# Optimization experiments

Hardware: AMD Instinct MI355X
Metric: run time of the kernel (lower is better)

## Reference

```python
"""One inference step of a hybrid decoder layer stack (DEPTH layers) serving a prompt group and a sample group with the same weights.

Each layer:
  mod = SiLU(c) @ w_ada + b_ada -> shift1, scale1, gate1, shift2, scale2, gate2 (per sequence)
  u = RMSNorm(x) * (1 + scale1) + shift1
  one combined input projection u @ w_in, columns partitioned into:
    short-conv branch A: B_a, C_a, h_a (each D_CONV_A)
    Mamba-2 branch B: z (D_INNER), xBC (D_XBC), dt (N_HEADS)
    branch gates: g_a, g_b (each D_MODEL)
  A: y_a = (B_a * conv3(C_a * h_a)) @ w_a_out                       (depthwise causal width-3 conv)
  B: xBC -> causal depthwise conv4 + SiLU -> x, B, C; chunked SSD scan (per-token exact);
     y = (ssd + D*x) * SiLU(z) -> group RMSNorm -> @ w_b_out
  x = x + gate1 * ((sigmoid(g_a) * y_a + sigmoid(g_b) * y_b) @ w_o)
  x = x + gate2 * (relu(RMSNorm(x) * (1 + scale2) + shift2) @ w_mlp1)^2 @ w_mlp2
Final RMSNorm.

Inputs:
  x_prompt (BATCH, SEQ, D_MODEL), x_sample (DEC_BATCH, DEC_SEQ, D_MODEL)
  c_prompt (BATCH, D_MODEL), c_sample (DEC_BATCH, D_MODEL)
  state_shortconv (DEPTH, DEC_BATCH, K_A-1, D_CONV_A)   last 2 conv-input rows of branch A
  state_ssm_conv  (DEPTH, DEC_BATCH, K_B-1, D_XBC)      last 3 pre-conv xBC rows of branch B
  state_ssm       (DEPTH, DEC_BATCH, N_HEADS, HEAD_DIM, D_STATE)  SSD recurrent state
  weights with a leading DEPTH axis, norm_f_g (D_MODEL,)
Output tuple:
  (y_prompt (BATCH, SEQ, D_MODEL), y_sample (DEC_BATCH, DEC_SEQ, D_MODEL),
   new_shortconv_prompt (DEPTH, BATCH, K_A-1, D_CONV_A), new_ssm_conv_prompt (DEPTH, BATCH, K_B-1, D_XBC),
   new_ssm_prompt (DEPTH, BATCH, N_HEADS, HEAD_DIM, D_STATE),
   new_shortconv_sample (DEPTH, DEC_BATCH, K_A-1, D_CONV_A), new_ssm_conv_sample (DEPTH, DEC_BATCH, K_B-1, D_XBC),
   new_ssm_sample (DEPTH, DEC_BATCH, N_HEADS, HEAD_DIM, D_STATE))
"""
import math
import jax, jax.numpy as jnp
from jax import lax
import numpy as np

D_MODEL = 1024
BATCH = 8
SEQ = 2048
DEPTH = 1
DEC_BATCH = 128
DEC_SEQ = 1

D_CONV_A = D_MODEL
K_A = 3
EXPAND = 2
D_INNER = EXPAND * D_MODEL
HEAD_DIM = 64
N_HEADS = D_INNER // HEAD_DIM
N_GROUPS = 4
HEADS_PER_GROUP = N_HEADS // N_GROUPS
D_STATE = 128
K_B = 4
CHUNK = 128
D_XBC = D_INNER + 2 * N_GROUPS * D_STATE
D_FF = 4 * D_MODEL
EPS = 1e-6

_SECTION_WIDTHS = [D_CONV_A, D_CONV_A, D_CONV_A, D_INNER, D_XBC, N_HEADS, D_MODEL, D_MODEL]
SPLIT_POINTS = [int(v) for v in np.cumsum(_SECTION_WIDTHS)[:-1]]
D_IN_PROJ = int(sum(_SECTION_WIDTHS))


def rmsnorm(x, g):
    xf = x.astype(jnp.float32)
    ms = jnp.mean(xf * xf, axis=-1, keepdims=True)
    return (xf * lax.rsqrt(ms + EPS) * g.astype(jnp.float32)).astype(x.dtype)


def group_rmsnorm(y, g):
    b, L, d = y.shape
    yf = y.astype(jnp.float32).reshape(b, L, N_GROUPS, d // N_GROUPS)
    ms = jnp.mean(yf * yf, axis=-1, keepdims=True)
    yn = (yf * lax.rsqrt(ms + EPS)).reshape(b, L, d)
    return (yn * g.astype(jnp.float32)).astype(y.dtype)


def causal_conv(u, prev, w, bias=None):
    K = w.shape[0]
    L = u.shape[1]
    full = jnp.concatenate([prev.astype(u.dtype), u], axis=1)
    out = full[:, 0:L] * w[0]
    for k in range(1, K):
        out = out + full[:, k:k + L] * w[k]
    if bias is not None:
        out = out + bias
    return out, full[:, L:]


def ssd(xh, dt, a, bm, cm, h0):
    b, L = xh.shape[0], xh.shape[1]
    q = min(CHUNK, L)
    nc = -(-L // q)
    pad = nc * q - L
    f32 = jnp.float32
    if pad:
        padt = lambda t: jnp.pad(t, [(0, 0), (0, pad)] + [(0, 0)] * (t.ndim - 2))
        xh, dt, bm, cm = padt(xh), padt(dt), padt(bm), padt(cm)
    G, R, P, N = N_GROUPS, HEADS_PER_GROUP, HEAD_DIM, D_STATE
    x = xh.reshape(b, nc, q, G, R, P).astype(f32)
    dtc = dt.reshape(b, nc, q, G, R)
    B = bm.reshape(b, nc, q, G, N).astype(f32)
    C = cm.reshape(b, nc, q, G, N).astype(f32)
    acs = jnp.cumsum(dtc * a.reshape(G, R), axis=2)
    acs_t = jnp.moveaxis(acs, 2, -1)
    seg = acs_t[..., :, None] - acs_t[..., None, :]
    causal = jnp.tril(jnp.ones((q, q), dtype=bool))
    lmat = jnp.exp(jnp.where(causal, seg, -jnp.inf))
    cb = jnp.einsum('bcqgn,bcsgn->bcgqs', C, B)
    wts = cb[:, :, :, None] * lmat * jnp.moveaxis(dtc, 2, -1)[..., None, :]
    y_diag = jnp.einsum('bcgrqs,bcsgrp->bcqgrp', wts, x)
    decay_end = jnp.exp(acs[:, :, -1:] - acs) * dtc
    states = jnp.einsum('bcsgn,bcsgr,bcsgrp->bcgrpn', B, decay_end, x)
    chunk_decay = jnp.exp(acs[:, :, -1])

    def step(h, inp):
        dec, st = inp
        return dec[..., None, None] * h + st, h

    h_last, h_in = lax.scan(step, h0.reshape(b, G, R, P, N).astype(f32),
                            (jnp.moveaxis(chunk_decay, 1, 0), jnp.moveaxis(states, 1, 0)))
    y_off = jnp.einsum('bcqgn,bcqgr,cbgrpn->bcqgrp', C, jnp.exp(acs), h_in)
    y = (y_diag + y_off).reshape(b, nc * q, N_HEADS, P)[:, :L]
    return y, h_last.reshape(b, N_HEADS, P, N)


def layer(x, c, st_a, st_bconv, st_ssm, w_ada, b_ada, norm1_g, w_in, conv_a_w, w_a_out,
          conv_b_w, conv_b_b, dt_bias, a_log, d_skip, ssm_norm_g, w_b_out, w_o,
          norm2_g, w_mlp1, w_mlp2):
    b_, L = x.shape[0], x.shape[1]
    mod = jax.nn.silu(c) @ w_ada + b_ada
    sh1, sc1, g1, sh2, sc2, g2 = jnp.split(mod[:, None, :], 6, axis=-1)
    u = rmsnorm(x, norm1_g) * (1 + sc1) + sh1
    proj = u @ w_in
    bgate, cgate, hval, z, xbc, dt_raw, ga, gb = jnp.split(proj, SPLIT_POINTS, axis=-1)
    conv_out, new_a = causal_conv(cgate * hval, st_a, conv_a_w)
    y_a = (bgate * conv_out) @ w_a_out
    xbc_c, new_bconv = causal_conv(xbc, st_bconv, conv_b_w, conv_b_b)
    xbc_c = jax.nn.silu(xbc_c)
    xs, bm, cm = jnp.split(xbc_c, [D_INNER, D_INNER + N_GROUPS * D_STATE], axis=-1)
    dt = jax.nn.softplus(dt_raw.astype(jnp.float32) + dt_bias.astype(jnp.float32))
    a = -jnp.exp(a_log.astype(jnp.float32))
    xh = xs.reshape(b_, L, N_HEADS, HEAD_DIM)
    y_s, new_ssm = ssd(xh, dt, a, bm.reshape(b_, L, N_GROUPS, D_STATE),
                       cm.reshape(b_, L, N_GROUPS, D_STATE), st_ssm)
    y_s = y_s + d_skip.astype(jnp.float32)[:, None] * xh.astype(jnp.float32)
    y_s = y_s.reshape(b_, L, D_INNER).astype(x.dtype) * jax.nn.silu(z)
    y_b = group_rmsnorm(y_s, ssm_norm_g) @ w_b_out
    merged = jax.nn.sigmoid(ga) * y_a + jax.nn.sigmoid(gb) * y_b
    x = x + g1 * (merged @ w_o)
    u2 = rmsnorm(x, norm2_g) * (1 + sc2) + sh2
    hmid = jnp.square(jax.nn.relu(u2 @ w_mlp1))
    x = x + g2 * (hmid @ w_mlp2)
    return x, new_a.astype(st_a.dtype), new_bconv.astype(st_bconv.dtype), new_ssm.astype(st_ssm.dtype)


def setup_inputs(seed: int = 0) -> dict:
    key = jax.random.key(seed)
    ks = jax.random.split(key, 32)
    f32 = jnp.float32

    def nrm(k, shape, scale):
        return jax.random.normal(k, shape, f32) * scale

    Ld = DEPTH
    dt0 = jnp.exp(jax.random.uniform(ks[10], (Ld, N_HEADS), f32, math.log(1e-3), math.log(1e-1)))
    return {
        'x_prompt': nrm(ks[0], (BATCH, SEQ, D_MODEL), 1.0),
        'x_sample': nrm(ks[1], (DEC_BATCH, DEC_SEQ, D_MODEL), 1.0),
        'c_prompt': nrm(ks[2], (BATCH, D_MODEL), 1.0),
        'c_sample': nrm(ks[3], (DEC_BATCH, D_MODEL), 1.0),
        'state_shortconv': nrm(ks[4], (Ld, DEC_BATCH, K_A - 1, D_CONV_A), 1.0),
        'state_ssm_conv': nrm(ks[5], (Ld, DEC_BATCH, K_B - 1, D_XBC), 1.0),
        'state_ssm': nrm(ks[6], (Ld, DEC_BATCH, N_HEADS, HEAD_DIM, D_STATE), 0.5),
        'w_ada': nrm(ks[7], (Ld, D_MODEL, 6 * D_MODEL), 0.5 * D_MODEL ** -0.5),
        'b_ada': nrm(ks[8], (Ld, 6 * D_MODEL), 0.02),
        'norm1_g': 1.0 + nrm(ks[9], (Ld, D_MODEL), 0.05),
        'w_in': nrm(ks[11], (Ld, D_MODEL, D_IN_PROJ), D_MODEL ** -0.5),
        'conv_a_w': nrm(ks[12], (Ld, K_A, D_CONV_A), K_A ** -0.5),
        'w_a_out': nrm(ks[13], (Ld, D_CONV_A, D_MODEL), D_CONV_A ** -0.5),
        'conv_b_w': nrm(ks[14], (Ld, K_B, D_XBC), K_B ** -0.5),
        'conv_b_b': nrm(ks[15], (Ld, D_XBC), 0.02),
        'dt_bias': dt0 + jnp.log(-jnp.expm1(-dt0)),
        'a_log': jnp.log(jax.random.uniform(ks[16], (Ld, N_HEADS), f32, 1.0, 16.0)),
        'd_skip': 1.0 + nrm(ks[17], (Ld, N_HEADS), 0.1),
        'ssm_norm_g': 1.0 + nrm(ks[18], (Ld, D_INNER), 0.05),
        'w_b_out': nrm(ks[19], (Ld, D_INNER, D_MODEL), D_INNER ** -0.5),
        'w_o': nrm(ks[20], (Ld, D_MODEL, D_MODEL), D_MODEL ** -0.5),
        'norm2_g': 1.0 + nrm(ks[21], (Ld, D_MODEL), 0.05),
        'w_mlp1': nrm(ks[22], (Ld, D_MODEL, D_FF), D_MODEL ** -0.5),
        'w_mlp2': nrm(ks[23], (Ld, D_FF, D_MODEL), D_FF ** -0.5),
        'norm_f_g': 1.0 + nrm(ks[24], (D_MODEL,), 0.05),
    }


def reference(x_prompt, x_sample, c_prompt, c_sample, state_shortconv, state_ssm_conv, state_ssm,
              w_ada, b_ada, norm1_g, w_in, conv_a_w, w_a_out, conv_b_w, conv_b_b, dt_bias, a_log,
              d_skip, ssm_norm_g, w_b_out, w_o, norm2_g, w_mlp1, w_mlp2, norm_f_g):
    yp, ys = x_prompt, x_sample
    bp = x_prompt.shape[0]
    pa, pbc, ps, sa, sbc, ss = [], [], [], [], [], []
    for l in range(DEPTH):
        lw = (w_ada[l], b_ada[l], norm1_g[l], w_in[l], conv_a_w[l], w_a_out[l], conv_b_w[l],
              conv_b_b[l], dt_bias[l], a_log[l], d_skip[l], ssm_norm_g[l], w_b_out[l], w_o[l],
              norm2_g[l], w_mlp1[l], w_mlp2[l])
        z_a = jnp.zeros((bp, K_A - 1, D_CONV_A), state_shortconv.dtype)
        z_bc = jnp.zeros((bp, K_B - 1, D_XBC), state_ssm_conv.dtype)
        z_s = jnp.zeros((bp, N_HEADS, HEAD_DIM, D_STATE), state_ssm.dtype)
        yp, na, nbc, ns = layer(yp, c_prompt, z_a, z_bc, z_s, *lw)
        pa.append(na); pbc.append(nbc); ps.append(ns)
        ys, na, nbc, ns = layer(ys, c_sample, state_shortconv[l], state_ssm_conv[l], state_ssm[l], *lw)
        sa.append(na); sbc.append(nbc); ss.append(ns)
    y_prompt = rmsnorm(yp, norm_f_g)
    y_sample = rmsnorm(ys, norm_f_g)
    return (y_prompt, y_sample, jnp.stack(pa), jnp.stack(pbc), jnp.stack(ps),
            jnp.stack(sa), jnp.stack(sbc), jnp.stack(ss))
```

## Files before the change

### kernel.hip

```cpp
#include <hip/hip_runtime.h>
#include <hip/hip_cooperative_groups.h>
#include <cstdio>
#include <cstdint>
namespace cg = cooperative_groups;
#define PROBE_EW 0
#define PROBE_CONV 0
#define PROBE_SSD 0
#define PROBE_SYNC 0
#define GSYNC() do { xcd_barrier(xb); if (PROBE_SYNC) xcd_barrier(xb); } while (0)

#define LAS __attribute__((address_space(3)))
typedef unsigned short bf16_t;
typedef short bf16x8 __attribute__((ext_vector_type(8)));
typedef short bf16x4 __attribute__((ext_vector_type(4)));
typedef float f32x4 __attribute__((ext_vector_type(4)));
typedef float f32x2 __attribute__((ext_vector_type(2)));
typedef unsigned u32x4 __attribute__((ext_vector_type(4)));
typedef unsigned u32x2 __attribute__((ext_vector_type(2)));

constexpr int D = 1024, NBP = 8, SEQ = 2048, MP = NBP * SEQ, NBS = 128, MTOT = MP + NBS, MPAD = 16640;
constexpr int DINP = 10496, DINNER = 2048, DXBC = 3072, NH = 32, HD = 64, DS = 128, DFF = 4096, DIN = 10272;
constexpr float EPS = 1e-6f;
constexpr size_t O_YP = 0, O_YS = 16777216, O_SCP = 16908288, O_SBP = 16924672, O_SSP = 16998400, O_SCS = 19095552, O_SBS = 19357696, O_SSS = 20537344;
constexpr size_t S1 = (size_t)MPAD * 1024 * 2;
// ... 5 lines not shown

struct Params {
    const float* in[25];
    float* out;
    unsigned char* ws;
};
enum { I_XP = 0, I_XS, I_CP, I_CS, I_STA, I_STB, I_STS, I_WADA, I_BADA, I_N1G, I_WIN, I_CAW, I_WAOUT, I_CBW, I_CBB, I_DTB, I_ALOG, I_DSKIP, I_SNG, I_WBOUT, I_WO, I_N2G, I_W1, I_W2, I_NFG };

__device__ __forceinline__ unsigned cvt_pk_bf16(float lo, float hi) { unsigned r; asm volatile("v_cvt_pk_bf16_f32 %0, %1, %2" : "=v"(r) : "v"(lo), "v"(hi)); return r; }
__device__ __forceinline__ bf16_t f2bf(float f) { unsigned u = __float_as_uint(f); u += 0x7FFFu + ((u >> 16) & 1u); return (bf16_t)(u >> 16); }
__device__ __forceinline__ float bf2f(bf16_t b) { return __uint_as_float(((unsigned)b) << 16); }
__device__ __forceinline__ float bflo(unsigned u) { return __uint_as_float(u << 16); }
__device__ __forceinline__ float bfhi(unsigned u) { return __uint_as_float(u & 0xffff0000u); }
__device__ __forceinline__ float sigmoidf_(float x) { return __builtin_amdgcn_rcpf(1.f + __expf(-x)); }
__device__ __forceinline__ float siluf_(float x) { return x * sigmoidf_(x); }
__device__ __forceinline__ float wave_sum(float v) {
#pragma unroll
    for (int o = 1; o < 64; o <<= 1) v += __shfl_xor(v, o);
    return v;
}


#define XB_TMO      128
#define XB_XCNT(j)  (256  + 64 * (j))
#define XB_XSUB(j)  (1280 + 64 * (j))
#define XB_XGEN(j)  (2304 + 64 * (j))
#define XB_TOP      3328
#define XB_TOPGEN   3392
#define XCD_BAR_WORDS 3456
#define XB_SPIN_CAP (1u << 18)
// ... 61 lines not shown
struct StaticOrder {
    int nM, nN, nwg, G, c;
    __host__ __device__ void init(int M, int N, int G_, int c_) { nM = M / BM; nN = N / BM; nwg = nM * nN; G = G_; c = c_; }
    __host__ __device__ bool next(int i, Unit& u) const {
        const long L = (long)i * G + c; if (L >= nwg) return false;
        int wgid = (int)L; { const int q = nwg / NXCD, r = nwg % NXCD, xcd = wgid % NXCD, off = wgid / NXCD; wgid = (xcd < r ? xcd * (q + 1) : r * (q + 1) + (xcd - r) * q) + off; }
        const int nig = WGM * nN, gid = wgid / nig, fm = gid * WGM, gsz = (nM - fm) < WGM ? (nM - fm) : WGM;
        u.pm = fm + ((wgid % nig) % gsz); u.pn = (wgid % nig) / gsz; return true;
    }
    __device__ __forceinline__ void a_ready(const Unit&) const {}
    __device__ __forceinline__ void done(const Unit&) const {}
};

template <class Epi, class Sched, bool ALIGN_EPI = false, bool SP2 = false>
__device__ __forceinline__ void gemm_phase(PG8_LAS unsigned char* lds, const Gemm g, const Sched& S, const Epi& E) {
    const int tid = threadIdx.x, wid = __builtin_amdgcn_readfirstlane(tid >> 6), lane = tid & 63, wr = wid >> 2, wc = wid & 3, fr = lane & 15, fq = lane >> 4;
    const int K = g.K, nt = K / BK;
    unsigned voffA[2], voffB[2];
#pragma unroll
    for (int i = 0; i < 2; ++i) { int R, C; stage_rc(tid * 16 + i * 8192, R, C); const int Rb = Epi::PERM ? ((R & ~31) + perm32(R & 31)) : R;
        voffA[i] = (unsigned)(R * K + C) * 2u; voffB[i] = (unsigned)(Rb * K + C) * 2u; }
    const size_t kstep = (size_t)(BK * 2);
    const size_t hstep = (size_t)HALF * K * 2;
    const size_t tstep = 2 * hstep;
    const unsigned ldsw = (unsigned)wid * 1024u;
    const int aoff = lds_byte(wr * 64 + fr, fq * 8), boff = lds_byte(wc * 32 + fr, fq * 8);
#define PG8_SA(b, h) (((b) * 2 + (h)) * HTB)
#define PG8_SB(b, h) ((4 + (b) * 2 + (h)) * HTB)
#define PG8_STAGE(bufoff, gbase, voff) do { _Pragma("unroll") for (int _i = 0; _i < 2; ++_i) \
        __builtin_amdgcn_global_load_lds((const unsigned*)((const char*)(gbase) + (voff)[_i]), (PG8_LAS unsigned*)(lds + (bufoff) + ldsw + _i * 8192), 16, 0, 0); } while (0)
#define PG8_LDA(dst, b, h) do { _Pragma("unroll") for (int m = 0; m < 4; ++m) _Pragma("unroll") for (int k = 0; k < 2; ++k) dst[m][k] = *(const PG8_LAS bf16x8*)(lds + PG8_SA(b, h) + aoff + m * 2048 + k * 1024); } while (0)
// ... 191 lines not shown
                    const float* src = xp ? (row < MP ? xp + (size_t)row * D : xs + (size_t)(row - MP) * D) : X1 + (size_t)row * D;
                    const float* gr = gate + (size_t)seq * 6144;
#pragma unroll
                    for (int bj = 0; bj < 2; ++bj)
#pragma unroll
                        for (int n = 0; n < 2; ++n) { const int c = col0 + bj * 128 + n * 16;
                            *(f32x4*)(X1 + (size_t)row * D + c) = *(const f32x4*)(src + c) + *(const f32x4*)(gr + c) * acc[ai][bj][m][n]; }
                } }
    }
};


template <int KS, class Epi>
__device__ __forceinline__ void skinny_gemm(LAS unsigned char* lds, const bf16_t* A, const bf16_t* Bt, int N, int K, const Epi& E) {
    constexpr int RT = 8 / KS;
    const int tid = threadIdx.x, lane = tid & 63, w = __builtin_amdgcn_readfirstlane(tid >> 6), fr = lane & 15, fq = lane >> 4;
    const int nitems = (N / 16) * KS, klen = K / KS;
    LAS f32x4* red = (LAS f32x4*)lds;
    for (int it = blockIdx.x; it < nitems; it += gridDim.x) {
        const int ct = it / KS, rg = it % KS, rt = rg * RT + (w % RT), kq = w / RT;
        const bf16_t* ap = A + (size_t)(16 * rt + fr) * K + kq * klen + fq * 8;
        const bf16_t* bp = Bt + (size_t)(16 * ct + fr) * K + kq * klen + fq * 8;
        f32x4 acc0 = (f32x4){0.f, 0.f, 0.f, 0.f}, acc1 = acc0;
        for (int k = 0; k < klen; k += 256) {
            bf16x8 a[8], b[8];
#pragma unroll
            for (int j = 0; j < 8; ++j) { a[j] = *(const bf16x8*)(ap + k + 32 * j); b[j] = *(const bf16x8*)(bp + k + 32 * j); }
#pragma unroll
            for (int j = 0; j < 8; j += 2) { acc0 = __builtin_amdgcn_mfma_f32_16x16x32_bf16(b[j], a[j], acc0, 0, 0, 0); acc1 = __builtin_amdgcn_mfma_f32_16x16x32_bf16(b[j + 1], a[j + 1], acc1, 0, 0, 0); }
        }
        f32x4 acc = acc0 + acc1;
        if (KS > 1) {
            if (kq > 0) red[w * 64 + lane] = acc;
            __syncthreads();
            if (kq == 0) {
#pragma unroll
                for (int q = 1; q < KS; ++q) acc = acc + red[(w + q * RT) * 64 + lane];
                E(16 * rt + fr, 16 * ct + 4 * fq, acc);
            }
            __syncthreads();
        } else E(16 * rt + fr, 16 * ct + 4 * fq, acc);
    }
}
__device__ __forceinline__ f32x4 cv4(const u32x2 u) { return (f32x4){bflo(u.x), bfhi(u.x), bflo(u.y), bfhi(u.y)}; }
__device__ __forceinline__ u32x2 pack4(const f32x4 v) { u32x2 o; o.x = cvt_pk_bf16(v[0], v[1]); o.y = cvt_pk_bf16(v[2], v[3]); return o; }
template <int MODE> struct SkGate {
    bf16_t* O; const bf16_t* G; const bf16_t* Y; int ldc;
    __device__ __forceinline__ void operator()(int r, int c, f32x4 v) const {
        const size_t off = (size_t)(MP + r) * ldc + c;
        if (MODE == 2) {
#pragma unroll
            for (int j = 0; j < 4; ++j) { const float a = fmaxf(v[j], 0.f); v[j] = a * a; }
        } else {
            const f32x4 g = cv4(*(const u32x2*)(G + off));
#pragma unroll
            for (int j = 0; j < 4; ++j) v[j] *= sigmoidf_(g[j]);
            if (MODE == 1) v = v + cv4(*(const u32x2*)(Y + off));
        }
        *(u32x2*)(O + off) = pack4(v);
// ... 58 lines not shown
}

__device__ __forceinline__ void rownorm_mod(const float* xrow, const float* g, const float* sc, const float* sh, bf16_t* orow, int lane) {
    f32x4 v[4]; float s = 0.f;
#pragma unroll
    for (int j = 0; j < 4; ++j) { v[j] = ((const f32x4*)xrow)[lane + 64 * j]; s += (v[j][0] * v[j][0] + v[j][1] * v[j][1]) + (v[j][2] * v[j][2] + v[j][3] * v[j][3]); }
    const float rstd = rsqrtf(wave_sum(s) * (1.f / D) + EPS);
#pragma unroll
    for (int j = 0; j < 4; ++j) { const int i4 = lane + 64 * j;
        const f32x4 gg = ((const f32x4*)g)[i4], scv = ((const f32x4*)sc)[i4], shv = ((const f32x4*)sh)[i4];
        const f32x4 o = v[j] * rstd * gg * (scv + 1.f) + shv;
        u32x2 w; w.x = cvt_pk_bf16(o[0], o[1]); w.y = cvt_pk_bf16(o[2], o[3]);
        ((u32x2*)orow)[i4] = w; }
}
__device__ __forceinline__ void phase_rownorm(const Params& p, const float* xp, const float* xs, const float* gvec, int sc_off, int sh_off, bf16_t* U) {
    const int lane = threadIdx.x & 63, gw = blockIdx.x * 8 + (threadIdx.x >> 6), NW = gridDim.x * 8;
    const float* mod = (const float*)(p.ws + OFF_MOD);
    for (int row = gw; row < MTOT; row += NW) {
        const int seq = row < MP ? (row >> 11) : (NBP + row - MP);
        const float* xrow = row < MP ? xp + (size_t)row * D : xs + (size_t)(row - MP) * D;
        rownorm_mod(xrow, gvec, mod + (size_t)seq * 6144 + sc_off, mod + (size_t)seq * 6144 + sh_off, U + (size_t)row * D, lane);
    }
}
__device__ __forceinline__ void phase_final(const Params& p) {
    const int lane = threadIdx.x & 63, gw = blockIdx.x * 8 + (threadIdx.x >> 6), NW = gridDim.x * 8;
    const float* X = (const float*)(p.ws + OFF_X1); const float* g = p.in[I_NFG];
    for (int row = gw; row < MTOT; row += NW) {
        const float* xrow = X + (size_t)row * D;
        float* orow = row < MP ? p.out + O_YP + (size_t)row * D : p.out + O_YS + (size_t)(row - MP) * D;
        f32x4 v[4]; float s = 0.f;
#pragma unroll
        for (int j = 0; j < 4; ++j) { v[j] = ((const f32x4*)xrow)[lane + 64 * j]; s += (v[j][0] * v[j][0] + v[j][1] * v[j][1]) + (v[j][2] * v[j][2] + v[j][3] * v[j][3]); }
        const float rstd = rsqrtf(wave_sum(s) * (1.f / D) + EPS);
#pragma unroll
        for (int j = 0; j < 4; ++j) ((f32x4*)orow)[lane + 64 * j] = v[j] * rstd * ((const f32x4*)g)[lane + 64 * j];
    }
}

struct F8 { f32x4 a, b; };
__device__ __forceinline__ F8 ld8bf(const bf16_t* p) { const u32x4 u = *(const u32x4*)p; F8 r; r.a = (f32x4){bflo(u.x), bfhi(u.x), bflo(u.y), bfhi(u.y)}; r.b = (f32x4){bflo(u.z), bfhi(u.z), bflo(u.w), bfhi(u.w)}; return r; }
// ... 76 lines not shown
        for (int i = 0; i < 8; ++i) { const int idx = tid + 512 * i, r = idx >> 5, hh = idx & 31;
            DTP[(size_t)(t0 + r) * 32 + hh] = t1[r * 33 + hh]; ACS[(size_t)(t0 + r) * 32 + hh] = t2[r * 33 + hh]; }
        __syncthreads();
    }
}

constexpr int RS = 272, RX = 144;
constexpr int L_C = 0, L_B = 34816, L_X = 69632, L_XW = 88064, L_H = 106496, L_ACS = 123904, L_DT = 124416;
__device__ __forceinline__ bf16x8 tr_frag(LAS unsigned char* base, int rstride, int k0, int c0, int lane) {
    const int i = lane & 15, g = lane >> 4, q = i >> 2, pp = i & 3;
    LAS unsigned char* a = base + (k0 + 8 * g + q) * rstride + (c0 + 4 * pp) * 2;
    const bf16x4 lo = __builtin_amdgcn_ds_read_tr16_b64_v4i16((LAS bf16x4*)a);
    const bf16x4 hi = __builtin_amdgcn_ds_read_tr16_b64_v4i16((LAS bf16x4*)(a + 4 * rstride));
    return (bf16x8){lo[0], lo[1], lo[2], lo[3], hi[0], hi[1], hi[2], hi[3]};
}
__device__ __forceinline__ void ssd_prompt_unit(const Params& p, LAS unsigned char* lds, int b, int h) {
    unsigned char* ws = p.ws;
    const bf16_t* XC = (const bf16_t*)(ws + OFF_XBCC); const bf16_t* Z = (const bf16_t*)(ws + OFF_Z);
    const float* DTP = (const float*)(ws + OFF_DTP); const float* ACS = (const float*)(ws + OFF_ACS);
    bf16_t* YG = (bf16_t*)(ws + OFF_YG); float* SSQ = (float*)(ws + OFF_SSQ);
    const int tid = threadIdx.x, lane = tid & 63, w = __builtin_amdgcn_readfirstlane(tid >> 6), fr = lane & 15, fq = lane >> 4, g = h >> 3;
    const float Dh = p.in[I_DSKIP][h];
    LAS float* sAcs = (LAS float*)(lds + L_ACS); LAS float* sDt = (LAS float*)(lds + L_DT);
    f32x4 hacc[4];
#pragma unroll
    for (int i = 0; i < 4; ++i) hacc[i] = (f32x4){0.f, 0.f, 0.f, 0.f};
    const int hpt = w & 3, hnb = (w >> 2) * 4;
    for (int c = 0; c < SEQ / 128; ++c) {
        const int t0 = b * SEQ + c * 128;
        u32x4 rc[4], rb[4], rx[2]; float wv[2];
        { const int ch = tid & 15, row = tid >> 4;
#pragma unroll
          for (int i = 0; i < 4; ++i) { const bf16_t* src = XC + (size_t)(t0 + row + 32 * i) * 3072; rb[i] = *(const u32x4*)(src + 2048 + g * 128 + ch * 8); rc[i] = *(const u32x4*)(src + 2560 + g * 128 + ch * 8); } }
        const float acs_last = ACS[(size_t)(t0 + 127) * 32 + h];
        { const int ch = tid & 7, row = tid >> 3;
#pragma unroll
          for (int i = 0; i < 2; ++i) { const int r = t0 + row + 64 * i; rx[i] = *(const u32x4*)(XC + (size_t)r * 3072 + h * 64 + ch * 8);
              wv[i] = __expf(acs_last - ACS[(size_t)r * 32 + h]) * DTP[(size_t)r * 32 + h]; } }
        float my_acs = 0.f, my_dt = 0.f;
        if (tid < 128) { my_acs = ACS[(size_t)(t0 + tid) * 32 + h]; my_dt = DTP[(size_t)(t0 + tid) * 32 + h]; }
        __syncthreads();
#pragma unroll
        for (int i = 0; i < 4; ++i) { u32x2 o; o.x = cvt_pk_bf16(hacc[i][0], hacc[i][1]); o.y = cvt_pk_bf16(hacc[i][2], hacc[i][3]);
            *(LAS u32x2*)(lds + L_H + (16 * hpt + fr) * RS + (16 * (hnb + i) + 4 * fq) * 2) = o; }
        { const int ch = tid & 15, row = tid >> 4;
#pragma unroll
          for (int i = 0; i < 4; ++i) { *(LAS u32x4*)(lds + L_B + (row + 32 * i) * RS + ch * 16) = rb[i]; *(LAS u32x4*)(lds + L_C + (row + 32 * i) * RS + ch * 16) = rc[i]; } }
        { const int ch = tid & 7, row = tid >> 3;
#pragma unroll
          for (int i = 0; i < 2; ++i) { *(LAS u32x4*)(lds + L_X + (row + 64 * i) * RX + ch * 16) = rx[i];
              const float s = wv[i]; u32x4 o;
              o.x = cvt_pk_bf16(bflo(rx[i].x) * s, bfhi(rx[i].x) * s); o.y = cvt_pk_bf16(bflo(rx[i].y) * s, bfhi(rx[i].y) * s);
              o.z = cvt_pk_bf16(bflo(rx[i].z) * s, bfhi(rx[i].z) * s); o.w = cvt_pk_bf16(bflo(rx[i].w) * s, bfhi(rx[i].w) * s);
              *(LAS u32x4*)(lds + L_XW + (row + 64 * i) * RX + ch * 16) = o; } }
        if (tid < 128) { sAcs[tid] = my_acs; sDt[tid] = my_dt; }
        __syncthreads();
        const int qrow = 16 * w + fr;
        bf16x8 cf[4];
#pragma unroll
        for (int kk = 0; kk < 4; ++kk) cf[kk] = *(const LAS bf16x8*)(lds + L_C + qrow * RS + (kk * 32 + fq * 8) * 2);
        f32x4 yacc[4];
#pragma unroll
        for (int i = 0; i < 4; ++i) yacc[i] = (f32x4){0.f, 0.f, 0.f, 0.f};
        const float acs_q = sAcs[qrow];
        if (c > 0) {
#pragma unroll
            for (int pt = 0; pt < 4; ++pt)
#pragma unroll
                for (int kk = 0; kk < 4; ++kk) { const bf16x8 hf = *(const LAS bf16x8*)(lds + L_H + (16 * pt + fr) * RS + (kk * 32 + fq * 8) * 2);
                    yacc[pt] = __builtin_amdgcn_mfma_f32_16x16x32_bf16(hf, cf[kk], yacc[pt], 0, 0, 0); }
            const float eq = __expf(acs_q);
#pragma unroll
            for (int pt = 0; pt < 4; ++pt) yacc[pt] = yacc[pt] * eq;
        }
#pragma unroll
        for (int st = 0; st < 8; ++st) {
            f32x4 sacc = (f32x4){0.f, 0.f, 0.f, 0.f};
#pragma unroll
            for (int kk = 0; kk < 4; ++kk) { const bf16x8 bfr = *(const LAS bf16x8*)(lds + L_B + (16 * st + fr) * RS + (kk * 32 + fq * 8) * 2);
                sacc = __builtin_amdgcn_mfma_f32_16x16x32_bf16(bfr, cf[kk], sacc, 0, 0, 0); }
            const int s0 = 16 * st + 4 * fq;
            const f32x4 as = *(const LAS f32x4*)(sAcs + s0), ds = *(const LAS f32x4*)(sDt + s0);
            float pv[4];
#pragma unroll
            for (int j = 0; j < 4; ++j) pv[j] = (s0 + j <= qrow) ? sacc[j] * __expf(acs_q - as[j]) * ds[j] : 0.f;
            u32x2 o; o.x = cvt_pk_bf16(pv[0], pv[1]); o.y = cvt_pk_bf16(pv[2], pv[3]);
            *(LAS u32x2*)(lds + L_C + qrow * RS + s0 * 2) = o;
        }
#pragma unroll
        for (int kk = 0; kk < 4; ++kk) { const bf16x8 pf = *(const LAS bf16x8*)(lds + L_C + qrow * RS + (kk * 32 + fq * 8) * 2);
#pragma unroll
            for (int pt = 0; pt < 4; ++pt) { const bf16x8 xf = tr_frag(lds + L_X, RX, kk * 32, 16 * pt, lane);
                yacc[pt] = __builtin_amdgcn_mfma_f32_16x16x32_bf16(xf, pf, yacc[pt], 0, 0, 0); } }
        { float ss = 0.f; const size_t trow = (size_t)(t0 + qrow);
#pragma unroll
          for (int pt = 0; pt < 4; ++pt) { const int pc = 16 * pt + 4 * fq;
              const u32x2 xv = *(const LAS u32x2*)(lds + L_X + qrow * RX + pc * 2);
              const u32x2 zv = *(const u32x2*)(Z + trow * 2048 + h * 64 + pc);
              const float x0 = bflo(xv.x), x1 = bfhi(xv.x), x2 = bflo(xv.y), x3 = bfhi(xv.y);
              const float g0 = (yacc[pt][0] + Dh * x0) * siluf_(bflo(zv.x)), g1 = (yacc[pt][1] + Dh * x1) * siluf_(bfhi(zv.x));
              const float g2 = (yacc[pt][2] + Dh * x2) * siluf_(bflo(zv.y)), g3 = (yacc[pt][3] + Dh * x3) * siluf_(bfhi(zv.y));
              ss += (g0 * g0 + g1 * g1) + (g2 * g2 + g3 * g3);
              u32x2 o; o.x = cvt_pk_bf16(g0, g1); o.y = cvt_pk_bf16(g2, g3);
              *(u32x2*)(YG + trow * 2048 + h * 64 + pc) = o; }
          ss += __shfl_xor(ss, 16); ss += __shfl_xor(ss, 32);
          if (fq == 0) SSQ[trow * 32 + h] = ss; }
        { const float dec = __expf(acs_last);
#pragma unroll
          for (int i = 0; i < 4; ++i) hacc[i] = hacc[i] * dec;
#pragma unroll
          for (int kk = 0; kk < 4; ++kk) { const bf16x8 xwf = tr_frag(lds + L_XW, RX, kk * 32, 16 * hpt, lane);
#pragma unroll
              for (int i = 0; i < 4; ++i) { const bf16x8 bf = tr_frag(lds + L_B, RS, kk * 32, 16 * (hnb + i), lane);
                  hacc[i] = __builtin_amdgcn_mfma_f32_16x16x32_bf16(bf, xwf, hacc[i], 0, 0, 0); } } }
    }
    float* so = p.out + O_SSP + (((size_t)b * NH + h) * HD + 16 * hpt + fr) * DS;
#pragma unroll
    for (int i = 0; i < 4; ++i) *(f32x4*)(so + 16 * (hnb + i) + 4 * fq) = hacc[i];
    __syncthreads();
}
__device__ __forceinline__ void ssd_sample_item(const Params& p, LAS unsigned char* lds, int b, int h) {
    unsigned char* ws = p.ws;
    const bf16_t* XC = (const bf16_t*)(ws + OFF_XBCC); const bf16_t* Z = (const bf16_t*)(ws + OFF_Z);
    const float* DTP = (const float*)(ws + OFF_DTP); bf16_t* YG = (bf16_t*)(ws + OFF_YG); float* SSQ = (float*)(ws + OFF_SSQ);
    LAS float* red = (LAS float*)lds;
    const int tid = threadIdx.x, n4 = tid & 31, pr = tid >> 5, r = MP + b, g = h >> 3;
    const float dt = DTP[(size_t)r * 32 + h], dA = __expf(dt * -expf(p.in[I_ALOG][h])), Dh = p.in[I_DSKIP][h];
    const bf16_t* xr = XC + (size_t)r * 3072;
    const u32x2 bu = *(const u32x2*)(xr + 2048 + g * 128 + 4 * n4), cu = *(const u32x2*)(xr + 2560 + g * 128 + 4 * n4);
    const f32x4 Bv = (f32x4){bflo(bu.x), bfhi(bu.x), bflo(bu.y), bfhi(bu.y)}, Cv = (f32x4){bflo(cu.x), bfhi(cu.x), bflo(cu.y), bfhi(cu.y)};
    const size_t sbase = (((size_t)b * NH + h) * HD) * DS;
#pragma unroll
    for (int i = 0; i < 4; ++i) { const int pp = pr + 16 * i;
        const float xv = bf2f(xr[h * 64 + pp]);
        const f32x4 h0 = *(const f32x4*)(p.in[I_STS] + sbase + (size_t)pp * DS + 4 * n4);
        const f32x4 hn = h0 * dA + Bv * (dt * xv);
        *(f32x4*)(p.out + O_SSS + sbase + (size_t)pp * DS + 4 * n4) = hn;
        float y = (hn[0] * Cv[0] + hn[1] * Cv[1]) + (hn[2] * Cv[2] + hn[3] * Cv[3]);
#pragma unroll
        for (int o = 1; o < 32; o <<= 1) y += __shfl_xor(y, o);
        if (n4 == 0) { const float gt = (y + Dh * xv) * siluf_(bf2f(Z[(size_t)r * 2048 + h * 64 + pp])); YG[(size_t)r * 2048 + h * 64 + pp] = f2bf(gt); red[pp] = gt * gt; } }
    __syncthreads();
    if (tid < 64) { const float v = wave_sum(red[tid]); if (tid == 0) SSQ[(size_t)r * 32 + h] = v; }
    __syncthreads();
}
__device__ __forceinline__ void phase_ssd(const Params& p, LAS unsigned char* lds) {
    for (int u = blockIdx.x; u < NBP * NH; u += gridDim.x) {
        const int xcd = u & 7, j = u >> 3, pair = xcd * 4 + (j >> 3), hr = j & 7;
        ssd_prompt_unit(p, lds, pair >> 2, (pair & 3) * 8 + hr);
    }
    for (int it = blockIdx.x; it < NBS * NH; it += gridDim.x) ssd_sample_item(p, lds, it >> 5, it & 31);
}
__device__ __forceinline__ void phase_gnorm(const Params& p) {
    bf16_t* YG = (bf16_t*)(p.ws + OFF_YG); const float* SSQ = (const float*)(p.ws + OFF_SSQ);
    for (int i = blockIdx.x * 512 + threadIdx.x; i < MTOT * 256; i += gridDim.x * 512) {
        const int row = i >> 8, cu = i & 255, g = cu >> 6;
        const f32x4 s0 = *(const f32x4*)(SSQ + (size_t)row * 32 + 8 * g), s1 = *(const f32x4*)(SSQ + (size_t)row * 32 + 8 * g + 4);
        const float rstd = rsqrtf(((s0[0] + s0[1]) + (s0[2] + s0[3]) + (s1[0] + s1[1]) + (s1[2] + s1[3])) * (1.f / 512.f) + EPS);
        bf16_t* q = YG + (size_t)row * 2048 + cu * 8;
        const F8 v = ld8bf(q);
        *(u32x4*)q = pack8(v.a * rstd, v.b * rstd);
    }
}

__global__ void __launch_bounds__(512, 2) fwd_megakernel(Params p) {
    extern __shared__ __attribute__((aligned(16))) unsigned char shm[];
    LAS unsigned char* lds = (LAS unsigned char*)shm;
    cg::grid_group grid = cg::this_grid();
    unsigned char* ws = p.ws;
    const int G = gridDim.x, cid = blockIdx.x;
// ... 106 lines not shown
```

Baseline: 1.311 ms.

## Overlap SSD chunk loads, skip masked blocks, and fold sample decode into prompt units

The prompt SSD unit now prefetches the next chunk's B/C/x/acs/dt into registers while the current chunk computes. The intra-chunk work is made triangular: each wave skips fully masked diagonal blocks, waves are paired for load balance, and the exp decay factors are precomputed in LDS. The single-token sample SSD items are interleaved into the prompt units at one item per chunk iteration, which removes the separate sample loop. Several MFMA loops are restructured to batch LDS reads ahead of the MFMAs, and threadIdx reads go through an opaque helper. In exchange there is more register pressure and a more intricate schedule, and it relies on 256 prompt units covering all 4096 sample items.

```diff
diff --git a/kernel.hip b/kernel.hip
--- a/kernel.hip
+++ b/kernel.hip
@@ -43,6 +43,8 @@
 __device__ __forceinline__ float bfhi(unsigned u) { return __uint_as_float(u & 0xffff0000u); }
 __device__ __forceinline__ float sigmoidf_(float x) { return __builtin_amdgcn_rcpf(1.f + __expf(-x)); }
 __device__ __forceinline__ float siluf_(float x) { return x * sigmoidf_(x); }
+__device__ __forceinline__ f32x4 cv4(const u32x2 u) { return (f32x4){bflo(u.x), bfhi(u.x), bflo(u.y), bfhi(u.y)}; }
+__device__ __forceinline__ int fresh_tid() { int t = threadIdx.x; asm volatile("" : "+v"(t)); __builtin_assume(t >= 0 && t < 512); return t; }
 __device__ __forceinline__ float wave_sum(float v) {
 #pragma unroll
     for (int o = 1; o < 64; o <<= 1) v += __shfl_xor(v, o);
@@ -134,7 +136,7 @@
 
 template <class Epi, class Sched, bool ALIGN_EPI = false, bool SP2 = false>
 __device__ __forceinline__ void gemm_phase(PG8_LAS unsigned char* lds, const Gemm g, const Sched& S, const Epi& E) {
-    const int tid = threadIdx.x, wid = __builtin_amdgcn_readfirstlane(tid >> 6), lane = tid & 63, wr = wid >> 2, wc = wid & 3, fr = lane & 15, fq = lane >> 4;
+    const int tid = fresh_tid(), wid = __builtin_amdgcn_readfirstlane(tid >> 6), lane = tid & 63, wr = wid >> 2, wc = wid & 3, fr = lane & 15, fq = lane >> 4;
     const int K = g.K, nt = K / BK;
     unsigned voffA[2], voffB[2];
 #pragma unroll
@@ -356,7 +358,7 @@
 template <int KS, class Epi>
 __device__ __forceinline__ void skinny_gemm(LAS unsigned char* lds, const bf16_t* A, const bf16_t* Bt, int N, int K, const Epi& E) {
     constexpr int RT = 8 / KS;
-    const int tid = threadIdx.x, lane = tid & 63, w = __builtin_amdgcn_readfirstlane(tid >> 6), fr = lane & 15, fq = lane >> 4;
+    const int tid = fresh_tid(), lane = tid & 63, w = __builtin_amdgcn_readfirstlane(tid >> 6), fr = lane & 15, fq = lane >> 4;
     const int nitems = (N / 16) * KS, klen = K / KS;
     LAS f32x4* red = (LAS f32x4*)lds;
     for (int it = blockIdx.x; it < nitems; it += gridDim.x) {
@@ -384,7 +386,6 @@
         } else E(16 * rt + fr, 16 * ct + 4 * fq, acc);
     }
 }
-__device__ __forceinline__ f32x4 cv4(const u32x2 u) { return (f32x4){bflo(u.x), bfhi(u.x), bflo(u.y), bfhi(u.y)}; }
 __device__ __forceinline__ u32x2 pack4(const f32x4 v) { u32x2 o; o.x = cvt_pk_bf16(v[0], v[1]); o.y = cvt_pk_bf16(v[2], v[3]); return o; }
 template <int MODE> struct SkGate {
     bf16_t* O; const bf16_t* G; const bf16_t* Y; int ldc;
@@ -473,7 +474,7 @@
         ((u32x2*)orow)[i4] = w; }
 }
 __device__ __forceinline__ void phase_rownorm(const Params& p, const float* xp, const float* xs, const float* gvec, int sc_off, int sh_off, bf16_t* U) {
-    const int lane = threadIdx.x & 63, gw = blockIdx.x * 8 + (threadIdx.x >> 6), NW = gridDim.x * 8;
+    const int tid_ = fresh_tid(), lane = tid_ & 63, gw = blockIdx.x * 8 + (tid_ >> 6), NW = gridDim.x * 8;
     const float* mod = (const float*)(p.ws + OFF_MOD);
     for (int row = gw; row < MTOT; row += NW) {
         const int seq = row < MP ? (row >> 11) : (NBP + row - MP);
@@ -482,7 +483,7 @@
     }
 }
 __device__ __forceinline__ void phase_final(const Params& p) {
-    const int lane = threadIdx.x & 63, gw = blockIdx.x * 8 + (threadIdx.x >> 6), NW = gridDim.x * 8;
+    const int tid_ = fresh_tid(), lane = tid_ & 63, gw = blockIdx.x * 8 + (tid_ >> 6), NW = gridDim.x * 8;
     const float* X = (const float*)(p.ws + OFF_X1); const float* g = p.in[I_NFG];
     for (int row = gw; row < MTOT; row += NW) {
         const float* xrow = X + (size_t)row * D;
@@ -589,32 +590,36 @@
     const bf16x4 hi = __builtin_amdgcn_ds_read_tr16_b64_v4i16((LAS bf16x4*)(a + 4 * rstride));
     return (bf16x8){lo[0], lo[1], lo[2], lo[3], hi[0], hi[1], hi[2], hi[3]};
 }
-__device__ __forceinline__ void ssd_prompt_unit(const Params& p, LAS unsigned char* lds, int b, int h) {
+constexpr int L_RED = 124928, L_CF = 125056;
+__device__ __forceinline__ void ssd_unit(const Params& p, LAS unsigned char* lds, int b, int h, int sbase) {
     unsigned char* ws = p.ws;
     const bf16_t* XC = (const bf16_t*)(ws + OFF_XBCC); const bf16_t* Z = (const bf16_t*)(ws + OFF_Z);
     const float* DTP = (const float*)(ws + OFF_DTP); const float* ACS = (const float*)(ws + OFF_ACS);
     bf16_t* YG = (bf16_t*)(ws + OFF_YG); float* SSQ = (float*)(ws + OFF_SSQ);
-    const int tid = threadIdx.x, lane = tid & 63, w = __builtin_amdgcn_readfirstlane(tid >> 6), fr = lane & 15, fq = lane >> 4, g = h >> 3;
+    const int tid = fresh_tid(), lane = tid & 63, w = __builtin_amdgcn_readfirstlane(tid >> 6), fr = lane & 15, fq = lane >> 4, g = h >> 3;
     const float Dh = p.in[I_DSKIP][h];
-    LAS float* sAcs = (LAS float*)(lds + L_ACS); LAS float* sDt = (LAS float*)(lds + L_DT);
+    LAS float* sAcs = (LAS float*)(lds + L_ACS); LAS float* sDt = (LAS float*)(lds + L_DT); LAS float* red = (LAS float*)(lds + L_RED);
     f32x4 hacc[4];
 #pragma unroll
     for (int i = 0; i < 4; ++i) hacc[i] = (f32x4){0.f, 0.f, 0.f, 0.f};
     const int hpt = w & 3, hnb = (w >> 2) * 4;
+    const int n4 = tid & 31, pr = tid >> 5;
+    u32x4 rc[4], rb[4], rx[2]; float wv[2], my_acs = 0.f, my_dt = 0.f, acs_last_n;
+#define SSD_PREFETCH(cc) do { const int _t0 = b * SEQ + (cc) * 128; \
+        { const int ch = tid & 15, row = tid >> 4; _Pragma("unroll") for (int i = 0; i < 4; ++i) { const bf16_t* src = XC + (size_t)(_t0 + row + 32 * i) * 3072; rb[i] = *(const u32x4*)(src + 2048 + g * 128 + ch * 8); rc[i] = *(const u32x4*)(src + 2560 + g * 128 + ch * 8); } } \
+        acs_last_n = ACS[(size_t)(_t0 + 127) * 32 + h]; \
+        { const int ch = tid & 7, row = tid >> 3; _Pragma("unroll") for (int i = 0; i < 2; ++i) { const int r = _t0 + row + 64 * i; rx[i] = *(const u32x4*)(XC + (size_t)r * 3072 + h * 64 + ch * 8); \
+              wv[i] = __expf(acs_last_n - ACS[(size_t)r * 32 + h]) * DTP[(size_t)r * 32 + h]; } } \
+        if (tid < 128) { my_acs = ACS[(size_t)(_t0 + tid) * 32 + h]; my_dt = DTP[(size_t)(_t0 + tid) * 32 + h]; } } while (0)
+    SSD_PREFETCH(0);
+    int prev_sr = -1, prev_sh = 0;
     for (int c = 0; c < SEQ / 128; ++c) {
         const int t0 = b * SEQ + c * 128;
-        u32x4 rc[4], rb[4], rx[2]; float wv[2];
-        { const int ch = tid & 15, row = tid >> 4;
-#pragma unroll
-          for (int i = 0; i < 4; ++i) { const bf16_t* src = XC + (size_t)(t0 + row + 32 * i) * 3072; rb[i] = *(const u32x4*)(src + 2048 + g * 128 + ch * 8); rc[i] = *(const u32x4*)(src + 2560 + g * 128 + ch * 8); } }
-        const float acs_last = ACS[(size_t)(t0 + 127) * 32 + h];
-        { const int ch = tid & 7, row = tid >> 3;
-#pragma unroll
-          for (int i = 0; i < 2; ++i) { const int r = t0 + row + 64 * i; rx[i] = *(const u32x4*)(XC + (size_t)r * 3072 + h * 64 + ch * 8);
-              wv[i] = __expf(acs_last - ACS[(size_t)r * 32 + h]) * DTP[(size_t)r * 32 + h]; } }
-        float my_acs = 0.f, my_dt = 0.f;
-        if (tid < 128) { my_acs = ACS[(size_t)(t0 + tid) * 32 + h]; my_dt = DTP[(size_t)(t0 + tid) * 32 + h]; }
         __syncthreads();
+        if (tid == 0 && prev_sr >= 0) { float v = 0.f;
+#pragma unroll
+            for (int i = 0; i < 16; ++i) v += red[i];
+            SSQ[(size_t)prev_sr * 32 + prev_sh] = v; }
 #pragma unroll
         for (int i = 0; i < 4; ++i) { u32x2 o; o.x = cvt_pk_bf16(hacc[i][0], hacc[i][1]); o.y = cvt_pk_bf16(hacc[i][2], hacc[i][3]);
             *(LAS u32x2*)(lds + L_H + (16 * hpt + fr) * RS + (16 * (hnb + i) + 4 * fq) * 2) = o; }
@@ -629,52 +634,102 @@
               o.z = cvt_pk_bf16(bflo(rx[i].z) * s, bfhi(rx[i].z) * s); o.w = cvt_pk_bf16(bflo(rx[i].w) * s, bfhi(rx[i].w) * s);
               *(LAS u32x4*)(lds + L_XW + (row + 64 * i) * RX + ch * 16) = o; } }
         if (tid < 128) { sAcs[tid] = my_acs; sDt[tid] = my_dt; }
+        const float acs_last = acs_last_n;
         __syncthreads();
-        const int qrow = 16 * w + fr;
+        const int qt = w < 4 ? w : 11 - w, qrow = 16 * qt + fr;
+        const size_t trow = (size_t)(t0 + qrow);
+        u32x2 zv[4];
+#pragma unroll
+        for (int pt = 0; pt < 4; ++pt) zv[pt] = *(const u32x2*)(Z + trow * 2048 + h * 64 + 16 * pt + 4 * fq);
+        const int sit = sbase + 256 * c; const bool has_s = sit < NBS * NH;
+        const int sb = sit >> 5, sh = sit & 31, sr = MP + sb, sg = sh >> 3;
+        f32x4 h0[4]; u32x2 sbu, scu; float sdt = 0.f, sxv[4], szv[4];
+        const size_t sbase_off = (((size_t)sb * NH + sh) * HD) * DS;
+        if (has_s) {
+            const bf16_t* xr = XC + (size_t)sr * 3072;
+#pragma unroll
+            for (int i = 0; i < 4; ++i) { const int pp = pr + 16 * i; h0[i] = __builtin_nontemporal_load((const f32x4*)(p.in[I_STS] + sbase_off + (size_t)pp * DS + 4 * n4));
+                sxv[i] = bf2f(xr[sh * 64 + pp]); szv[i] = bf2f(Z[(size_t)sr * 2048 + sh * 64 + pp]); }
+            sbu = *(const u32x2*)(xr + 2048 + sg * 128 + 4 * n4); scu = *(const u32x2*)(xr + 2560 + sg * 128 + 4 * n4);
+            sdt = DTP[(size_t)sr * 32 + sh];
+        }
         bf16x8 cf[4];
 #pragma unroll
         for (int kk = 0; kk < 4; ++kk) cf[kk] = *(const LAS bf16x8*)(lds + L_C + qrow * RS + (kk * 32 + fq * 8) * 2);
         f32x4 yacc[4];
 #pragma unroll
         for (int i = 0; i < 4; ++i) yacc[i] = (f32x4){0.f, 0.f, 0.f, 0.f};
-        const float acs_q = sAcs[qrow];
+        const float acs_q = sAcs[qrow], acs_q0 = sAcs[16 * qt];
+        LAS float* cfac = (LAS float*)(lds + L_CF) + w * 128;
+#pragma unroll
+        for (int i = 0; i < 2; ++i) { const int sidx = lane + 64 * i; if (sidx < 16 * qt) cfac[sidx] = __expf(acs_q0 - sAcs[sidx]) * sDt[sidx]; }
+        const float r_q = __expf(acs_q - acs_q0);
         if (c > 0) {
 #pragma unroll
-            for (int pt = 0; pt < 4; ++pt)
-#pragma unroll
-                for (int kk = 0; kk < 4; ++kk) { const bf16x8 hf = *(const LAS bf16x8*)(lds + L_H + (16 * pt + fr) * RS + (kk * 32 + fq * 8) * 2);
-                    yacc[pt] = __builtin_amdgcn_mfma_f32_16x16x32_bf16(hf, cf[kk], yacc[pt], 0, 0, 0); }
+            for (int pp = 0; pp < 2; ++pp) {
+                bf16x8 hf[2][4];
+#pragma unroll
+                for (int a = 0; a < 2; ++a)
+#pragma unroll
+                    for (int kk = 0; kk < 4; ++kk) hf[a][kk] = *(const LAS bf16x8*)(lds + L_H + (16 * (2 * pp + a) + fr) * RS + (kk * 32 + fq * 8) * 2);
+#pragma unroll
+                for (int kk = 0; kk < 4; ++kk)
+#pragma unroll
+                    for (int a = 0; a < 2; ++a) yacc[2 * pp + a] = __builtin_amdgcn_mfma_f32_16x16x32_bf16(hf[a][kk], cf[kk], yacc[2 * pp + a], 0, 0, 0);
+            }
             const float eq = __expf(acs_q);
 #pragma unroll
             for (int pt = 0; pt < 4; ++pt) yacc[pt] = yacc[pt] * eq;
         }
-#pragma unroll
-        for (int st = 0; st < 8; ++st) {
-            f32x4 sacc = (f32x4){0.f, 0.f, 0.f, 0.f};
-#pragma unroll
-            for (int kk = 0; kk < 4; ++kk) { const bf16x8 bfr = *(const LAS bf16x8*)(lds + L_B + (16 * st + fr) * RS + (kk * 32 + fq * 8) * 2);
-                sacc = __builtin_amdgcn_mfma_f32_16x16x32_bf16(bfr, cf[kk], sacc, 0, 0, 0); }
-            const int s0 = 16 * st + 4 * fq;
-            const f32x4 as = *(const LAS f32x4*)(sAcs + s0), ds = *(const LAS f32x4*)(sDt + s0);
-            float pv[4];
-#pragma unroll
-            for (int j = 0; j < 4; ++j) pv[j] = (s0 + j <= qrow) ? sacc[j] * __expf(acs_q - as[j]) * ds[j] : 0.f;
-            u32x2 o; o.x = cvt_pk_bf16(pv[0], pv[1]); o.y = cvt_pk_bf16(pv[2], pv[3]);
-            *(LAS u32x2*)(lds + L_C + qrow * RS + s0 * 2) = o;
-        }
-#pragma unroll
-        for (int kk = 0; kk < 4; ++kk) { const bf16x8 pf = *(const LAS bf16x8*)(lds + L_C + qrow * RS + (kk * 32 + fq * 8) * 2);
-#pragma unroll
-            for (int pt = 0; pt < 4; ++pt) { const bf16x8 xf = tr_frag(lds + L_X, RX, kk * 32, 16 * pt, lane);
-                yacc[pt] = __builtin_amdgcn_mfma_f32_16x16x32_bf16(xf, pf, yacc[pt], 0, 0, 0); } }
-        { float ss = 0.f; const size_t trow = (size_t)(t0 + qrow);
+        for (int sp = 0; 2 * sp <= qt; ++sp) {
+            const bool two = 2 * sp + 1 <= qt;
+            bf16x8 bfr[2][4];
+#pragma unroll
+            for (int kk = 0; kk < 4; ++kk) bfr[0][kk] = *(const LAS bf16x8*)(lds + L_B + (16 * (2 * sp) + fr) * RS + (kk * 32 + fq * 8) * 2);
+            if (two) {
+#pragma unroll
+                for (int kk = 0; kk < 4; ++kk) bfr[1][kk] = *(const LAS bf16x8*)(lds + L_B + (16 * (2 * sp + 1) + fr) * RS + (kk * 32 + fq * 8) * 2);
+            }
+            f32x4 sacc[2];
+            sacc[0] = (f32x4){0.f, 0.f, 0.f, 0.f}; sacc[1] = sacc[0];
+#pragma unroll
+            for (int kk = 0; kk < 4; ++kk) sacc[0] = __builtin_amdgcn_mfma_f32_16x16x32_bf16(bfr[0][kk], cf[kk], sacc[0], 0, 0, 0);
+            if (two) {
+#pragma unroll
+                for (int kk = 0; kk < 4; ++kk) sacc[1] = __builtin_amdgcn_mfma_f32_16x16x32_bf16(bfr[1][kk], cf[kk], sacc[1], 0, 0, 0);
+            }
+#pragma unroll
+            for (int a = 0; a < 2; ++a) { const int st = 2 * sp + a, s0 = 16 * st + 4 * fq;
+                float pv[4];
+                if (st < qt) { const f32x4 cc = *(const LAS f32x4*)(cfac + s0);
+#pragma unroll
+                    for (int j = 0; j < 4; ++j) pv[j] = sacc[a][j] * r_q * cc[j];
+                } else if (st == qt) { const f32x4 as = *(const LAS f32x4*)(sAcs + s0), ds = *(const LAS f32x4*)(sDt + s0);
+#pragma unroll
+                    for (int j = 0; j < 4; ++j) pv[j] = (s0 + j <= qrow) ? sacc[a][j] * __expf(acs_q - as[j]) * ds[j] : 0.f;
+                } else {
+#pragma unroll
+                    for (int j = 0; j < 4; ++j) pv[j] = 0.f;
+                }
+                u32x2 o; o.x = cvt_pk_bf16(pv[0], pv[1]); o.y = cvt_pk_bf16(pv[2], pv[3]);
+                *(LAS u32x2*)(lds + L_C + qrow * RS + s0 * 2) = o; }
+        }
+        if (c + 1 < SEQ / 128) SSD_PREFETCH(c + 1);
+        for (int kk = 0; kk <= (qt >> 1); ++kk) {
+            bf16x8 xf[4];
+            const bf16x8 pf = *(const LAS bf16x8*)(lds + L_C + qrow * RS + (kk * 32 + fq * 8) * 2);
+#pragma unroll
+            for (int pt = 0; pt < 4; ++pt) xf[pt] = tr_frag(lds + L_X, RX, kk * 32, 16 * pt, lane);
+#pragma unroll
+            for (int pt = 0; pt < 4; ++pt) yacc[pt] = __builtin_amdgcn_mfma_f32_16x16x32_bf16(xf[pt], pf, yacc[pt], 0, 0, 0);
+        }
+        { float ss = 0.f;
 #pragma unroll
           for (int pt = 0; pt < 4; ++pt) { const int pc = 16 * pt + 4 * fq;
               const u32x2 xv = *(const LAS u32x2*)(lds + L_X + qrow * RX + pc * 2);
-              const u32x2 zv = *(const u32x2*)(Z + trow * 2048 + h * 64 + pc);
               const float x0 = bflo(xv.x), x1 = bfhi(xv.x), x2 = bflo(xv.y), x3 = bfhi(xv.y);
-              const float g0 = (yacc[pt][0] + Dh * x0) * siluf_(bflo(zv.x)), g1 = (yacc[pt][1] + Dh * x1) * siluf_(bfhi(zv.x));
-              const float g2 = (yacc[pt][2] + Dh * x2) * siluf_(bflo(zv.y)), g3 = (yacc[pt][3] + Dh * x3) * siluf_(bfhi(zv.y));
+              const float g0 = (yacc[pt][0] + Dh * x0) * siluf_(bflo(zv[pt].x)), g1 = (yacc[pt][1] + Dh * x1) * siluf_(bfhi(zv[pt].x));
+              const float g2 = (yacc[pt][2] + Dh * x2) * siluf_(bflo(zv[pt].y)), g3 = (yacc[pt][3] + Dh * x3) * siluf_(bfhi(zv[pt].y));
               ss += (g0 * g0 + g1 * g1) + (g2 * g2 + g3 * g3);
               u32x2 o; o.x = cvt_pk_bf16(g0, g1); o.y = cvt_pk_bf16(g2, g3);
               *(u32x2*)(YG + trow * 2048 + h * 64 + pc) = o; }
@@ -684,51 +739,58 @@
 #pragma unroll
           for (int i = 0; i < 4; ++i) hacc[i] = hacc[i] * dec;
 #pragma unroll
-          for (int kk = 0; kk < 4; ++kk) { const bf16x8 xwf = tr_frag(lds + L_XW, RX, kk * 32, 16 * hpt, lane);
-#pragma unroll
-              for (int i = 0; i < 4; ++i) { const bf16x8 bf = tr_frag(lds + L_B, RS, kk * 32, 16 * (hnb + i), lane);
-                  hacc[i] = __builtin_amdgcn_mfma_f32_16x16x32_bf16(bf, xwf, hacc[i], 0, 0, 0); } } }
-    }
+          for (int kp = 0; kp < 2; ++kp) {
+              bf16x8 xwf[2], bf[2][4];
+#pragma unroll
+              for (int a = 0; a < 2; ++a) { const int kk = 2 * kp + a;
+                  xwf[a] = tr_frag(lds + L_XW, RX, kk * 32, 16 * hpt, lane);
+#pragma unroll
+                  for (int i = 0; i < 4; ++i) bf[a][i] = tr_frag(lds + L_B, RS, kk * 32, 16 * (hnb + i), lane); }
+              __builtin_amdgcn_sched_barrier(0);
+#pragma unroll
+              for (int a = 0; a < 2; ++a)
+#pragma unroll
+                  for (int i = 0; i < 4; ++i) hacc[i] = __builtin_amdgcn_mfma_f32_16x16x32_bf16(bf[a][i], xwf[a], hacc[i], 0, 0, 0);
+          } }
+        prev_sr = -1;
+        if (has_s) {
+            const float dA = __expf(sdt * -expf(p.in[I_ALOG][sh])), sD = p.in[I_DSKIP][sh];
+            const f32x4 Bv = cv4(sbu), Cv = cv4(scu);
+            float part = 0.f;
+#pragma unroll
+            for (int i = 0; i < 4; ++i) { const int pp = pr + 16 * i;
+                const f32x4 hn = h0[i] * dA + Bv * (sdt * sxv[i]);
+                __builtin_nontemporal_store(hn, (f32x4*)(p.out + O_SSS + sbase_off + (size_t)pp * DS + 4 * n4));
+                float y = (hn[0] * Cv[0] + hn[1] * Cv[1]) + (hn[2] * Cv[2] + hn[3] * Cv[3]);
+#pragma unroll
+                for (int o = 1; o < 32; o <<= 1) y += __shfl_xor(y, o);
+                const float gt = (y + sD * sxv[i]) * siluf_(szv[i]);
+                if (n4 == 0) YG[(size_t)sr * 2048 + sh * 64 + pp] = f2bf(gt);
+                part += gt * gt; }
+            if (n4 == 0) red[pr] = part;
+            prev_sr = sr; prev_sh = sh;
+        }
+    }
+#undef SSD_PREFETCH
     float* so = p.out + O_SSP + (((size_t)b * NH + h) * HD + 16 * hpt + fr) * DS;
 #pragma unroll
     for (int i = 0; i < 4; ++i) *(f32x4*)(so + 16 * (hnb + i) + 4 * fq) = hacc[i];
     __syncthreads();
-}
-__device__ __forceinline__ void ssd_sample_item(const Params& p, LAS unsigned char* lds, int b, int h) {
-    unsigned char* ws = p.ws;
-    const bf16_t* XC = (const bf16_t*)(ws + OFF_XBCC); const bf16_t* Z = (const bf16_t*)(ws + OFF_Z);
-    const float* DTP = (const float*)(ws + OFF_DTP); bf16_t* YG = (bf16_t*)(ws + OFF_YG); float* SSQ = (float*)(ws + OFF_SSQ);
-    LAS float* red = (LAS float*)lds;
-    const int tid = threadIdx.x, n4 = tid & 31, pr = tid >> 5, r = MP + b, g = h >> 3;
-    const float dt = DTP[(size_t)r * 32 + h], dA = __expf(dt * -expf(p.in[I_ALOG][h])), Dh = p.in[I_DSKIP][h];
-    const bf16_t* xr = XC + (size_t)r * 3072;
-    const u32x2 bu = *(const u32x2*)(xr + 2048 + g * 128 + 4 * n4), cu = *(const u32x2*)(xr + 2560 + g * 128 + 4 * n4);
-    const f32x4 Bv = (f32x4){bflo(bu.x), bfhi(bu.x), bflo(bu.y), bfhi(bu.y)}, Cv = (f32x4){bflo(cu.x), bfhi(cu.x), bflo(cu.y), bfhi(cu.y)};
-    const size_t sbase = (((size_t)b * NH + h) * HD) * DS;
-#pragma unroll
-    for (int i = 0; i < 4; ++i) { const int pp = pr + 16 * i;
-        const float xv = bf2f(xr[h * 64 + pp]);
-        const f32x4 h0 = *(const f32x4*)(p.in[I_STS] + sbase + (size_t)pp * DS + 4 * n4);
-        const f32x4 hn = h0 * dA + Bv * (dt * xv);
-        *(f32x4*)(p.out + O_SSS + sbase + (size_t)pp * DS + 4 * n4) = hn;
-        float y = (hn[0] * Cv[0] + hn[1] * Cv[1]) + (hn[2] * Cv[2] + hn[3] * Cv[3]);
-#pragma unroll
-        for (int o = 1; o < 32; o <<= 1) y += __shfl_xor(y, o);
-        if (n4 == 0) { const float gt = (y + Dh * xv) * siluf_(bf2f(Z[(size_t)r * 2048 + h * 64 + pp])); YG[(size_t)r * 2048 + h * 64 + pp] = f2bf(gt); red[pp] = gt * gt; } }
-    __syncthreads();
-    if (tid < 64) { const float v = wave_sum(red[tid]); if (tid == 0) SSQ[(size_t)r * 32 + h] = v; }
+    if (tid == 0 && prev_sr >= 0) { float v = 0.f;
+#pragma unroll
+        for (int i = 0; i < 16; ++i) v += red[i];
+        SSQ[(size_t)prev_sr * 32 + prev_sh] = v; }
     __syncthreads();
 }
 __device__ __forceinline__ void phase_ssd(const Params& p, LAS unsigned char* lds) {
     for (int u = blockIdx.x; u < NBP * NH; u += gridDim.x) {
         const int xcd = u & 7, j = u >> 3, pair = xcd * 4 + (j >> 3), hr = j & 7;
-        ssd_prompt_unit(p, lds, pair >> 2, (pair & 3) * 8 + hr);
-    }
-    for (int it = blockIdx.x; it < NBS * NH; it += gridDim.x) ssd_sample_item(p, lds, it >> 5, it & 31);
+        ssd_unit(p, lds, pair >> 2, (pair & 3) * 8 + hr, u);
+    }
 }
 __device__ __forceinline__ void phase_gnorm(const Params& p) {
     bf16_t* YG = (bf16_t*)(p.ws + OFF_YG); const float* SSQ = (const float*)(p.ws + OFF_SSQ);
-    for (int i = blockIdx.x * 512 + threadIdx.x; i < MTOT * 256; i += gridDim.x * 512) {
+    for (int i = blockIdx.x * 512 + fresh_tid(); i < MTOT * 256; i += gridDim.x * 512) {
         const int row = i >> 8, cu = i & 255, g = cu >> 6;
         const f32x4 s0 = *(const f32x4*)(SSQ + (size_t)row * 32 + 8 * g), s1 = *(const f32x4*)(SSQ + (size_t)row * 32 + 8 * g + 4);
         const float rstd = rsqrtf(((s0[0] + s0[1]) + (s0[2] + s0[3]) + (s1[0] + s1[1]) + (s1[2] + s1[3])) * (1.f / 512.f) + EPS);
```

Result: faster. 1.226 ms (-6.4%).
